# Kernel optimization log

Measured on AMD Instinct MI355X. Metric: run time of the kernel, lower is better.

## Reference

```python
"""One inference step (DEPTH layers) of a hybrid causal decoder trunk: HGRN2 gated linear
recurrence (state expansion) in parallel with a chunked causal gMLP spatial-gating mixer,
merged by per-channel sigmoid gates, followed by a gated ConvFFN; sandwich RMSNorm on every sub-layer.

Inputs:
  x_prompt       (BATCH, SEQ, D_MODEL)       new sequences, positions 0..SEQ-1
  x_sample       (DEC_BATCH, DEC_SEQ, D_MODEL) new tokens at positions PAST_LEN..PAST_LEN+DEC_SEQ-1
  state_hgrn     (DEPTH, DEC_BATCH, H_A, DK_A, DV_A)   HGRN2 recurrent matrix state after PAST_LEN tokens
  cache_ffn_conv (DEPTH, DEC_BATCH, CONV_W-1, 2*D_FF)  last CONV_W-1 up-projected FFN rows
  weights (stacked over DEPTH; lb_param has DEPTH+1 rows)
Output tuple:
  (y_prompt          (BATCH, SEQ, D_MODEL),
   y_sample          (DEC_BATCH, DEC_SEQ, D_MODEL),
   new_state_hgrn_prompt (DEPTH, BATCH, H_A, DK_A, DV_A),
   new_state_hgrn_sample (DEPTH, DEC_BATCH, H_A, DK_A, DV_A),
   new_conv_prompt   (DEPTH, BATCH, CONV_W-1, 2*D_FF),
   new_conv_sample   (DEPTH, DEC_BATCH, CONV_W-1, 2*D_FF),
   new_gmlp_v_sample (DEPTH, DEC_BATCH, DEC_SEQ, D_B))   normalised v rows of the chunk opened at PAST_LEN
"""
import jax, jax.numpy as jnp
from jax import lax
import numpy as np

D_MODEL = 1024
BATCH = 8
SEQ = 2048
DEPTH = 1
DEC_BATCH = 128
DEC_SEQ = 4

H_A = 8
DK_A = 128
DV_A = 64
D_QA = H_A * DK_A
D_VA = H_A * DV_A
HGRN_CHUNK = 64
H_B = 4
CH_B = 128
D_B = H_B * CH_B
CHUNK = 128
D_FF = 2816
CONV_W = 3
EPS = 1e-6

SIZES = (D_QA, D_QA, D_VA, D_VA, D_B, D_B, D_MODEL, D_MODEL)
D_IN = sum(SIZES)
SPLIT_IDX = tuple(int(s) for s in np.cumsum(SIZES)[:-1])


def rms_norm(x, g):
    xf = x.astype(jnp.float32)
    y = xf * lax.rsqrt(jnp.mean(xf * xf, axis=-1, keepdims=True) + EPS)
    return (y * g.astype(jnp.float32)).astype(x.dtype)


def layer_norm(x, g, b):
    xf = x.astype(jnp.float32)
    mu = jnp.mean(xf, axis=-1, keepdims=True)
    xc = xf - mu
    y = xc * lax.rsqrt(jnp.mean(xc * xc, axis=-1, keepdims=True) + EPS)
    return (y * g.astype(jnp.float32) + b.astype(jnp.float32)).astype(x.dtype)


def hgrn2_chunk(S, q, k, i, logf):
    C = q.shape[-2]
    b = jnp.cumsum(logf, axis=-2)
    causal = jnp.tril(jnp.ones((C, C), dtype=bool))
    diff = b[..., :, None, :] - b[..., None, :, :]
    decay = jnp.exp(jnp.where(causal[:, :, None], diff, -jnp.inf))
    scores = jnp.einsum('bhtk,bhtsk,bhsk->bhts', q, decay, k)
    o = jnp.einsum('bhts,bhsv->bhtv', scores, i) + jnp.einsum('bhtk,bhkv->bhtv', q * jnp.exp(b), S)
    b_last = b[..., -1:, :]
    S_new = jnp.exp(b_last[..., 0, :])[..., None] * S + jnp.einsum('bhsk,bhsv->bhkv', k * jnp.exp(b_last - b), i)
    return S_new, o


def hgrn2_mixer(q, f_logit, i, S0, lb):
    B, L, _ = q.shape
    qf = jax.nn.silu(q.astype(jnp.float32))
    f = lb + (1.0 - lb) * jax.nn.sigmoid(f_logit.astype(jnp.float32))
    logf = jnp.log(f)
    k = 1.0 - f
    heads = lambda t, d: t.reshape(B, L, H_A, d).transpose(0, 2, 1, 3)
    qh, kh, lfh = heads(qf, DK_A), heads(k, DK_A), heads(logf, DK_A)
    ih = heads(i.astype(jnp.float32), DV_A)
    C = HGRN_CHUNK if L % HGRN_CHUNK == 0 else L
    nc = L // C
    to_chunks = lambda t: jnp.moveaxis(t.reshape(B, H_A, nc, C, t.shape[-1]), 2, 0)
    S_fin, o = lax.scan(lambda S, xs: hgrn2_chunk(S, *xs), S0.astype(jnp.float32),
                        (to_chunks(qh), to_chunks(kh), to_chunks(ih), to_chunks(lfh)))
    o = jnp.moveaxis(o, 0, 2).reshape(B, H_A, L, DV_A).transpose(0, 2, 1, 3)
    return o, S_fin


def chunk_spatial_gate(u, vn, w_s, b_s):
    B, L, _ = u.shape
    c = min(L, CHUNK)
    n = L // c
    vg = vn.reshape(B, n, c, H_B, CH_B)
    w = jnp.tril(w_s[:, :c, :c])
    s = jnp.einsum('gts,bnsgc->bntgc', w, vg) + b_s[:, :c].T[None, None, :, :, None]
    return u * s.reshape(B, L, D_B)


def decoder_layer(x, S0, conv_prev, lb, mix_pre_g, w_in, hgrn_norm_g, gmlp_ln_g, gmlp_ln_b, w_s, b_s,
                  w_pa, w_pb, w_o, mix_post_g, ffn_pre_g, w_up, conv_w, conv_b, w_down, ffn_post_g):
    B, L, _ = x.shape
    xn = rms_norm(x, mix_pre_g)
    z = xn @ w_in
    q, f_logit, i, og, u, v, ga, gb = jnp.split(z, SPLIT_IDX, axis=-1)
    oa, S_new = hgrn2_mixer(q, f_logit, i, S0, lb)
    oa = rms_norm(oa.astype(x.dtype), hgrn_norm_g) * jax.nn.silu(og.reshape(B, L, H_A, DV_A))
    oa = oa.reshape(B, L, D_VA)
    vn = layer_norm(jax.nn.gelu(v), gmlp_ln_g, gmlp_ln_b)
    ob = chunk_spatial_gate(jax.nn.gelu(u), vn, w_s, b_s)
    h = jax.nn.sigmoid(ga) * (oa @ w_pa) + jax.nn.sigmoid(gb) * (ob @ w_pb)
    x = x + rms_norm(h @ w_o, mix_post_g)
    xn = rms_norm(x, ffn_pre_g)
    up = xn @ w_up
    hp = jnp.concatenate([conv_prev.astype(up.dtype), up], axis=1)
    conv = conv_b + sum(conv_w[j] * hp[:, j:j + L] for j in range(CONV_W))
    gate, val = jnp.split(conv, 2, axis=-1)
    x = x + rms_norm((jax.nn.gelu(gate) * val) @ w_down, ffn_post_g)
    return x, S_new, hp[:, -(CONV_W - 1):], vn


def setup_inputs(seed: int = 0) -> dict:
    key = jax.random.key(seed)
    ks = jax.random.split(key, 24)
    nrm = lambda k, shape, s: jax.random.normal(k, shape, jnp.float32) * s
    gain = lambda k, shape: 1.0 + 0.05 * jax.random.normal(k, shape, jnp.float32)
    return {
        'x_prompt': nrm(ks[0], (BATCH, SEQ, D_MODEL), 1.0),
        'x_sample': nrm(ks[1], (DEC_BATCH, DEC_SEQ, D_MODEL), 1.0),
        'state_hgrn': nrm(ks[2], (DEPTH, DEC_BATCH, H_A, DK_A, DV_A), 0.5),
        'cache_ffn_conv': nrm(ks[3], (DEPTH, DEC_BATCH, CONV_W - 1, 2 * D_FF), 1.0),
        'lb_param': nrm(ks[4], (DEPTH + 1, D_QA), 0.1),
        'mix_pre_g': gain(ks[5], (DEPTH, D_MODEL)),
        'w_in': nrm(ks[6], (DEPTH, D_MODEL, D_IN), D_MODEL ** -0.5),
        'hgrn_norm_g': gain(ks[7], (DEPTH, DV_A)),
        'gmlp_ln_g': gain(ks[8], (DEPTH, D_B)),
        'gmlp_ln_b': nrm(ks[9], (DEPTH, D_B), 0.02),
        'w_s': nrm(ks[10], (DEPTH, H_B, CHUNK, CHUNK), CHUNK ** -0.5),
        'b_s': 1.0 + nrm(ks[11], (DEPTH, H_B, CHUNK), 0.1),
        'w_pa': nrm(ks[12], (DEPTH, D_VA, D_MODEL), D_VA ** -0.5),
        'w_pb': nrm(ks[13], (DEPTH, D_B, D_MODEL), D_B ** -0.5),
        'w_o': nrm(ks[14], (DEPTH, D_MODEL, D_MODEL), D_MODEL ** -0.5),
        'mix_post_g': gain(ks[15], (DEPTH, D_MODEL)),
        'ffn_pre_g': gain(ks[16], (DEPTH, D_MODEL)),
        'w_up': nrm(ks[17], (DEPTH, D_MODEL, 2 * D_FF), D_MODEL ** -0.5),
        'conv_w': nrm(ks[18], (DEPTH, CONV_W, 2 * D_FF), CONV_W ** -0.5),
        'conv_b': nrm(ks[19], (DEPTH, 2 * D_FF), 0.02),
        'w_down': nrm(ks[20], (DEPTH, D_FF, D_MODEL), D_FF ** -0.5),
        'ffn_post_g': gain(ks[21], (DEPTH, D_MODEL)),
    }


def reference(x_prompt, x_sample, state_hgrn, cache_ffn_conv, lb_param, mix_pre_g, w_in, hgrn_norm_g,
              gmlp_ln_g, gmlp_ln_b, w_s, b_s, w_pa, w_pb, w_o, mix_post_g, ffn_pre_g, w_up, conv_w,
              conv_b, w_down, ffn_post_g):
    lb_all = jnp.cumsum(jax.nn.softmax(lb_param.astype(jnp.float32), axis=0), axis=0)
    yp, ys = x_prompt, x_sample
    sp_l, ss_l, cp_l, cs_l, vs_l = [], [], [], [], []
    S_zero = jnp.zeros((x_prompt.shape[0], H_A, DK_A, DV_A), jnp.float32)
    conv_zero = jnp.zeros((x_prompt.shape[0], CONV_W - 1, 2 * D_FF), x_prompt.dtype)
    for l in range(DEPTH):
        w = (mix_pre_g[l], w_in[l], hgrn_norm_g[l], gmlp_ln_g[l], gmlp_ln_b[l], w_s[l], b_s[l],
             w_pa[l], w_pb[l], w_o[l], mix_post_g[l], ffn_pre_g[l], w_up[l], conv_w[l], conv_b[l],
             w_down[l], ffn_post_g[l])
        yp, sp, cp, _ = decoder_layer(yp, S_zero, conv_zero, lb_all[l], *w)
        ys, ss, cs, vs = decoder_layer(ys, state_hgrn[l], cache_ffn_conv[l], lb_all[l], *w)
        sp_l.append(sp); ss_l.append(ss); cp_l.append(cp); cs_l.append(cs); vs_l.append(vs)
    return (yp, ys, jnp.stack(sp_l), jnp.stack(ss_l), jnp.stack(cp_l), jnp.stack(cs_l), jnp.stack(vs_l))
```

## Files before the change

kernel.hip:

```cpp
#include <hip/hip_runtime.h>
#include <cstdio>
#include <cstdint>
namespace pg8 {
#define PG8_LAS __attribute__((address_space(3)))
typedef unsigned short bf16_t;
typedef short bf16x8 __attribute__((ext_vector_type(8)));
typedef float f32x4 __attribute__((ext_vector_type(4)));
typedef unsigned u32x4 __attribute__((ext_vector_type(4)));
constexpr int BM = 256, BK = 64, HALF = 128, HTB = HALF * BK * 2  , STAGE_BYTES = 8 * HTB, NXCD = 8, WGM = 8;

__host__ __device__ __forceinline__ int lds_byte(int r, int c) { const int st = (r >> 4) * 2 + (c >> 5), rr = r & 15, cc = c & 31, ob = rr * 64 + cc * 2; return st * 1024 + (ob ^ (((ob >> 9) & 1) << 5)); }
__host__ __device__ __forceinline__ void stage_rc(int b, int& R, int& C) { const int st = b / 1024, sb = b % 1024, swz = sb ^ (((sb >> 9) & 1) << 5); R = (st >> 1) * 16 + swz / 64; C = (st & 1) * 32 + (swz % 64) / 2; }
__host__ __device__ __forceinline__ int perm32(int rho) { const int n = rho >> 4, i = rho & 15; return 8 * (i >> 2) + 4 * n + (i & 3); }

struct Unit { int pm, pn; };
struct Gemm { const bf16_t* A; const bf16_t* Bt; int M, N, K, lda; };

struct StaticOrder {
    int nM, nN, nwg, G, c;
    __host__ __device__ void init(int M, int N, int G_, int c_) { nM = M / BM; nN = N / BM; nwg = nM * nN; G = G_; c = c_; }
    __host__ __device__ bool next(int i, Unit& u) const {
        const long L = (long)i * G + c; if (L >= nwg) return false;
        int wgid = (int)L; { const int q = nwg / NXCD, r = nwg % NXCD, xcd = wgid % NXCD, off = wgid / NXCD; wgid = (xcd < r ? xcd * (q + 1) : r * (q + 1) + (xcd - r) * q) + off; }
        const int nig = WGM * nN, gid = wgid / nig, fm = gid * WGM, gsz = (nM - fm) < WGM ? (nM - fm) : WGM;
// ... 249 lines not shown
        else if (pn < 8) { if (u.pm < 64) run_hgrn(acc, u, wr, wc, fr, fq); else run<1>(acc, u, wr, wc, fr, fq); }
        else if (pn < 10) run<2>(acc, u, wr, wc, fr, fq);
        else if (pn < 12) run<0>(acc, u, wr, wc, fr, fq);
        else if (pn < 16) run<3>(acc, u, wr, wc, fr, fq);
        else run<4>(acc, u, wr, wc, fr, fq);
    }
};
struct EpiGateF32 {
    static constexpr bool PERM = true, AFTER_DRAIN = false;
    float* C; const bf16_t* Z; int gcol;
    __device__ __forceinline__ void operator()(const f32x4 (&acc)[2][2][4][2], const Unit& u, int wr, int wc, int fr, int fq) const {
        const int row0 = u.pm * BM + wr * 64 + fr, col0 = u.pn * BM + wc * 32 + 8 * fq;
#pragma unroll
        for (int ai = 0; ai < 2; ++ai)
#pragma unroll
            for (int m = 0; m < 4; ++m) { const size_t r = (size_t)(row0 + ai * HALF + m * 16);
#pragma unroll
                for (int bj = 0; bj < 2; ++bj) { const u32x4 gw = *(const u32x4*)(Z + r * 6144 + gcol + col0 + bj * HALF);
                    const f32x4 a = acc[ai][bj][m][0], b = acc[ai][bj][m][1];
                    f32x4 o0, o1; o0[0] = a[0] * bf_lo(gw.x); o0[1] = a[1] * bf_hi(gw.x); o0[2] = a[2] * bf_lo(gw.y); o0[3] = a[3] * bf_hi(gw.y);
                    o1[0] = b[0] * bf_lo(gw.z); o1[1] = b[1] * bf_hi(gw.z); o1[2] = b[2] * bf_lo(gw.w); o1[3] = b[3] * bf_hi(gw.w);
                    float* p = C + r * 1024 + col0 + bj * HALF; *(f32x4*)p = o0; *(f32x4*)(p + 4) = o1; } }
    }
};
struct EpiComb {
    static constexpr bool PERM = true, AFTER_DRAIN = false;
    bf16_t* H; const float* Hf; const bf16_t* Z; int gcol;
    __device__ __forceinline__ void operator()(const f32x4 (&acc)[2][2][4][2], const Unit& u, int wr, int wc, int fr, int fq) const {
        const int row0 = u.pm * BM + wr * 64 + fr, col0 = u.pn * BM + wc * 32 + 8 * fq;
#pragma unroll
        for (int ai = 0; ai < 2; ++ai)
#pragma unroll
            for (int m = 0; m < 4; ++m) { const size_t r = (size_t)(row0 + ai * HALF + m * 16);
#pragma unroll
                for (int bj = 0; bj < 2; ++bj) { const u32x4 gw = *(const u32x4*)(Z + r * 6144 + gcol + col0 + bj * HALF);
                    const float* hp = Hf + r * 1024 + col0 + bj * HALF; const f32x4 h0 = *(const f32x4*)hp, h1 = *(const f32x4*)(hp + 4);
                    const f32x4 a = acc[ai][bj][m][0], b = acc[ai][bj][m][1];
                    u32x4 w; w.x = cvt_pk_bf16(h0[0] + a[0] * bf_lo(gw.x), h0[1] + a[1] * bf_hi(gw.x)); w.y = cvt_pk_bf16(h0[2] + a[2] * bf_lo(gw.y), h0[3] + a[3] * bf_hi(gw.y));
                    w.z = cvt_pk_bf16(h1[0] + b[0] * bf_lo(gw.z), h1[1] + b[1] * bf_hi(gw.z)); w.w = cvt_pk_bf16(h1[2] + b[2] * bf_lo(gw.w), h1[3] + b[3] * bf_hi(gw.w));
                    *(u32x4*)(H + r * 1024 + col0 + bj * HALF) = w; } }
    }
};
}
constexpr int NWAVES = 8, NT = 512;
constexpr int MP = 16384, MS = 512, M = MP + MS;
constexpr int D = 1024, DIN = 6144, FF = 2816, FF2 = 5632;
constexpr int ZQ = 0, ZF = 1024, ZI = 2048, ZOG = 2560, ZU = 3072, ZV = 3584, ZGA = 4096, ZGB = 5120;
constexpr float EPS = 1e-6f;
constexpr size_t O_YP = 0, O_YS = 16777216, O_SP = 17301504, O_SS = 17825792, O_CP = 26214400, O_CS = 26304512, O_VS = 27746304, O_END = 28008448;
constexpr size_t MiB = 1u << 20, KiB = 1u << 10;
constexpr size_t WS_CTL = 0, CTL_ZERO_BYTES = 1 * MiB;
constexpr size_t WS_WIN = 1 * MiB, WS_WPA = 13 * MiB, WS_WPB = 14 * MiB, WS_WO = 15 * MiB, WS_WUP = 17 * MiB, WS_WDN = 28 * MiB;
constexpr size_t WS_LB = 33 * MiB + 512 * KiB;
constexpr size_t WS_XN = 34 * MiB;
constexpr size_t WS_Z = 67 * MiB;
constexpr size_t WS_OA = 265 * MiB, WS_OB = 281 * MiB + 512 * KiB;
constexpr size_t WS_HF = 298 * MiB;
constexpr size_t WS_H = 364 * MiB;
constexpr size_t WS_Y = 67 * MiB;
constexpr size_t WS_UP = 133 * MiB;
constexpr size_t WS_G = 314 * MiB + 512 * KiB;
constexpr size_t WS_END = 406 * MiB;
constexpr int CW_BAR = 4096;

constexpr int RING_OFF = 0, RING_BYTES = 131072;
constexpr int LDSCTL_OFF = RING_BYTES, MISC_OFF = LDSCTL_OFF + 320;
constexpr int AUX_OFF = RING_BYTES + 1024;
constexpr int LDS_BYTES = 147456;

#define GAS __attribute__((address_space(1)))
#define LAS __attribute__((address_space(3)))
typedef unsigned short bf16;
typedef unsigned v4u __attribute__((ext_vector_type(4)));
typedef unsigned v2u __attribute__((ext_vector_type(2)));
typedef float f32x4 __attribute__((ext_vector_type(4)));
#define LDS_WAIT() asm volatile("s_waitcnt lgkmcnt(0)" ::: "memory")
__device__ __forceinline__ unsigned f2bf(float f) { unsigned u = __builtin_bit_cast(unsigned, f); return (u + 0x7fffu + ((u >> 16) & 1u)) >> 16; }
__device__ __forceinline__ unsigned pk2(float lo, float hi) { return f2bf(lo) | (f2bf(hi) << 16); }
__device__ __forceinline__ float bf2f(unsigned short h) { return __uint_as_float(((unsigned)h) << 16); }
__device__ __forceinline__ float bflo(unsigned w) { return __uint_as_float(w << 16); }
__device__ __forceinline__ float bfhi(unsigned w) { return __uint_as_float(w & 0xffff0000u); }
__device__ __forceinline__ float wave_sum(float v) {
#pragma unroll
    for (int o = 1; o < 64; o <<= 1) v += __shfl_xor(v, o);
    return v;
}

#define XB_TMO      128
#define XB_XCNT(j)  (256  + 64 * (j))
#define XB_XSUB(j)  (1280 + 64 * (j))
#define XB_XGEN(j)  (2304 + 64 * (j))
#define XB_TOP      3328
#define XB_TOPGEN   3392
#define XCD_BAR_WORDS 3456
#define XB_SPIN_CAP (1u << 18)
__device__ __forceinline__ unsigned xb_ld(unsigned* p)              { return __hip_atomic_load(p, __ATOMIC_RELAXED, __HIP_MEMORY_SCOPE_AGENT); }
__device__ __forceinline__ unsigned xb_add(unsigned* p, unsigned v) { return __hip_atomic_fetch_add(p, v, __ATOMIC_RELAXED, __HIP_MEMORY_SCOPE_AGENT); }
__device__ __forceinline__ unsigned xb_xcc_id() { return (unsigned)__builtin_amdgcn_s_getreg((3 << 11) | 20) & 0xFu; }
#define XB_SPIN(cond, bar) do { unsigned _sp = 0; while (cond) { __builtin_amdgcn_s_sleep(1); \
    if ((++_sp & 255u) == 0u) { if (xb_ld(&(bar)[XB_TMO])) break; if (_sp > XB_SPIN_CAP) { atomicAdd(&(bar)[XB_TMO], 1u); break; } } } } while (0)
struct XcdBarrier { unsigned* bar; unsigned x; volatile LAS unsigned* st; };
__device__ __forceinline__ XcdBarrier xcd_barrier_post(unsigned* bar, volatile LAS unsigned* st) {
    XcdBarrier b; b.bar = bar; b.x = xb_xcc_id(); b.st = st;
    if (threadIdx.x == 0) (void)xb_add(&bar[XB_XCNT(b.x)], 1u);
    return b;
}
// ... 209 lines not shown
        for (int e = 0; e < 8; ++e) { g2[e] = g1[e]; g1[e] = g0[e]; v2[e] = v1[e]; v1[e] = v0[e]; }
    }
}
typedef short bf16x8v __attribute__((ext_vector_type(8)));
typedef short s16x4 __attribute__((ext_vector_type(4)));
constexpr int HC_PQ = 272, HC_PI = 144;
constexpr int HC_Q0 = 0, HC_KH0 = 17408, HC_I0 = 34816, HC_P0 = 44032, HC_D0 = 53248, HC_BUF = 53760;
constexpr int HC_KT = 2 * HC_BUF, HC_SSQ = HC_KT + 17408, HC_END = HC_SSQ + 1024;
static_assert(HC_END <= RING_BYTES, "HGRN LDS map");
#define HC_BAR() do { asm volatile("s_waitcnt lgkmcnt(0)" ::: "memory"); __builtin_amdgcn_s_barrier(); asm volatile("" ::: "memory"); } while (0)
__device__ __forceinline__ unsigned mul_bf2(unsigned a, unsigned b) { return pg8::cvt_pk_bf16(bflo(a) * bflo(b), bfhi(a) * bfhi(b)); }

struct HcRegs { v4u q[4], e[4], kt[4], kh[4], iv[2]; };
__device__ __forceinline__ void hc_load(HcRegs& R, const bf16* Z, const bf16* ZX, int grow0, int h, int ptid) {
#pragma unroll
    for (int j = 0; j < 4; ++j) { const int id = ptid + 256 * j, row = id >> 4, pc = id & 15; const size_t gr = (size_t)(grow0 + row);
        R.q[j] = *(const GAS v4u*)(Z + gr * DIN + ZQ + 128 * h + 8 * pc); R.e[j] = *(const GAS v4u*)(Z + gr * DIN + ZF + 128 * h + 8 * pc);
        R.kt[j] = *(const GAS v4u*)(ZX + gr * 2048 + 128 * h + 8 * pc); R.kh[j] = *(const GAS v4u*)(ZX + gr * 2048 + 1024 + 128 * h + 8 * pc); }
#pragma unroll
    for (int j = 0; j < 2; ++j) { const int id = ptid + 256 * j, row = id >> 3, pc = id & 7; R.iv[j] = *(const GAS v4u*)(Z + (size_t)(grow0 + row) * DIN + ZI + 64 * h + 8 * pc); }
}
__device__ __forceinline__ void hc_write(const HcRegs& R, LAS unsigned char* lds, LAS unsigned char* Bx, int ptid) {
#pragma unroll
    for (int j = 0; j < 4; ++j) { const int id = ptid + 256 * j, row = id >> 4, pc = id & 15;
        v4u qt; qt.x = mul_bf2(R.q[j].x, R.e[j].x); qt.y = mul_bf2(R.q[j].y, R.e[j].y); qt.z = mul_bf2(R.q[j].z, R.e[j].z); qt.w = mul_bf2(R.q[j].w, R.e[j].w);
        *(LAS v4u*)(Bx + HC_Q0 + row * HC_PQ + pc * 16) = qt;
        *(LAS v4u*)(lds + HC_KT + row * HC_PQ + pc * 16) = R.kt[j];
        *(LAS v4u*)(Bx + HC_KH0 + row * HC_PQ + pc * 16) = R.kh[j];
        if (row == 63) { LAS f32x4* dp = (LAS f32x4*)(Bx + HC_D0 + pc * 32);
            dp[0] = (f32x4){bflo(R.e[j].x), bfhi(R.e[j].x), bflo(R.e[j].y), bfhi(R.e[j].y)}; dp[1] = (f32x4){bflo(R.e[j].z), bfhi(R.e[j].z), bflo(R.e[j].w), bfhi(R.e[j].w)}; } }
#pragma unroll
    for (int j = 0; j < 2; ++j) { const int id = ptid + 256 * j, row = id >> 3, pc = id & 7; *(LAS v4u*)(Bx + HC_I0 + row * HC_PI + pc * 16) = R.iv[j]; }
}
__device__ __forceinline__ void hc_pcomp(LAS unsigned char* lds, LAS unsigned char* Bx, int pw, int c, int g) {
    const int ti = pw, t = 16 * ti + c;
#pragma unroll
    for (int si = 0; si < 4; ++si) { f32x4 acc = {0.f, 0.f, 0.f, 0.f};
        if (si <= ti) {
#pragma unroll
            for (int k4 = 0; k4 < 4; ++k4) { const bf16x8v a = *(const LAS bf16x8v*)(lds + HC_KT + (16 * si + c) * HC_PQ + (32 * k4 + 8 * g) * 2);
                const bf16x8v bq = *(const LAS bf16x8v*)(Bx + HC_Q0 + (16 * ti + c) * HC_PQ + (32 * k4 + 8 * g) * 2);
                acc = __builtin_amdgcn_mfma_f32_16x16x32_bf16(a, bq, acc, 0, 0, 0); } }
        const int s0 = 16 * si + 4 * g;
        v2u w; w.x = pg8::cvt_pk_bf16(s0 <= t ? acc[0] : 0.f, s0 + 1 <= t ? acc[1] : 0.f); w.y = pg8::cvt_pk_bf16(s0 + 2 <= t ? acc[2] : 0.f, s0 + 3 <= t ? acc[3] : 0.f);
        *(LAS v2u*)(Bx + HC_P0 + t * HC_PI + s0 * 2) = w; }
}
__device__ __forceinline__ bf16x8v hc_tr8(const LAS unsigned char* p, int rowpitch4) {
    const s16x4 v0 = __builtin_amdgcn_ds_read_tr16_b64_v4i16((LAS s16x4*)p), v1 = __builtin_amdgcn_ds_read_tr16_b64_v4i16((LAS s16x4*)(p + rowpitch4));
    return __builtin_shufflevector(v0, v1, 0, 1, 2, 3, 4, 5, 6, 7);
}
struct HcCons { f32x4 S[8]; f32x4 O[4]; float gs[16]; };
__device__ __forceinline__ void hc_main(HcCons& K, LAS unsigned char* lds, LAS unsigned char* Bx, int w, int c, int g, int q, int p, const bf16* Z, int grow0, int h) {
    const int vs = 16 * w;
#pragma unroll
    for (int mt = 0; mt < 4; ++mt)
#pragma unroll
        for (int r = 0; r < 4; ++r) K.gs[4 * mt + r] = bf2f(Z[(size_t)(grow0 + 16 * mt + 4 * g + r) * DIN + ZOG + 64 * h + vs + c]);
    bf16x8v bI[2];
#pragma unroll
    for (int ks = 0; ks < 2; ++ks) bI[ks] = hc_tr8(Bx + HC_I0 + (32 * ks + 8 * g + q) * HC_PI + (vs + 4 * p) * 2, 4 * HC_PI);
#pragma unroll
    for (int mt = 0; mt < 4; ++mt) { K.O[mt] = (f32x4){0.f, 0.f, 0.f, 0.f};
#pragma unroll
        for (int ks = 0; ks < 2; ++ks) { const bf16x8v a = *(const LAS bf16x8v*)(Bx + HC_P0 + (16 * mt + c) * HC_PI + (32 * ks + 8 * g) * 2);
            K.O[mt] = __builtin_amdgcn_mfma_f32_16x16x32_bf16(a, bI[ks], K.O[mt], 0, 0, 0); } }
#pragma unroll
    for (int k4 = 0; k4 < 4; ++k4) {
        v4u sb; sb.x = pg8::cvt_pk_bf16(K.S[2 * k4][0], K.S[2 * k4][1]); sb.y = pg8::cvt_pk_bf16(K.S[2 * k4][2], K.S[2 * k4][3]);
        sb.z = pg8::cvt_pk_bf16(K.S[2 * k4 + 1][0], K.S[2 * k4 + 1][1]); sb.w = pg8::cvt_pk_bf16(K.S[2 * k4 + 1][2], K.S[2 * k4 + 1][3]);
        const bf16x8v bS = __builtin_bit_cast(bf16x8v, sb);
#pragma unroll
        for (int mt = 0; mt < 4; ++mt) { const LAS unsigned char* qp = Bx + HC_Q0 + (16 * mt + c) * HC_PQ + (32 * k4 + 4 * g) * 2;
            const v2u a0 = *(const LAS v2u*)qp, a1 = *(const LAS v2u*)(qp + 32);
            const bf16x8v a = __builtin_bit_cast(bf16x8v, (v4u){a0.x, a0.y, a1.x, a1.y});
            K.O[mt] = __builtin_amdgcn_mfma_f32_16x16x32_bf16(a, bS, K.O[mt], 0, 0, 0); } }
#pragma unroll
    for (int kt = 0; kt < 8; ++kt) { const f32x4 d4 = *(const LAS f32x4*)(Bx + HC_D0 + (16 * kt + 4 * g) * 4); K.S[kt] = K.S[kt] * d4;
#pragma unroll
        for (int ks = 0; ks < 2; ++ks) { const bf16x8v a = hc_tr8(Bx + HC_KH0 + (32 * ks + 8 * g + q) * HC_PQ + (16 * kt + 4 * p) * 2, 4 * HC_PQ);
            K.S[kt] = __builtin_amdgcn_mfma_f32_16x16x32_bf16(a, bI[ks], K.S[kt], 0, 0, 0); } }
    LAS float* ssq = (LAS float*)(lds + HC_SSQ);
#pragma unroll
    for (int mt = 0; mt < 4; ++mt)
#pragma unroll
        for (int r = 0; r < 4; ++r) { float s = K.O[mt][r] * K.O[mt][r]; s += __shfl_xor(s, 1); s += __shfl_xor(s, 2); s += __shfl_xor(s, 4); s += __shfl_xor(s, 8);
            if (c == 0) ssq[w * 64 + 16 * mt + 4 * g + r] = s; }
}
__device__ __forceinline__ void hc_epi(const HcCons& K, LAS unsigned char* lds, int w, int c, int g, int grow0, int h, bf16* OA, float gn) {
    const LAS float* ssq = (const LAS float*)(lds + HC_SSQ); const int vs = 16 * w;
#pragma unroll
    for (int mt = 0; mt < 4; ++mt)
#pragma unroll
        for (int r = 0; r < 4; ++r) { const int t = 16 * mt + 4 * g + r; const float ss = (ssq[t] + ssq[64 + t]) + (ssq[128 + t] + ssq[192 + t]);
            const float rn = 1.0f / sqrtf(ss * (1.f / 64.f) + EPS);
            OA[(size_t)(grow0 + t) * 512 + 64 * h + vs + c] = (bf16)f2bf(K.O[mt][r] * rn * gn * K.gs[4 * mt + r]); }
}
__device__ __forceinline__ void hgrn_chunked(LAS unsigned char* lds, const bf16* Z, const bf16* ZX, int b, int h, float* Sout, bf16* OA, const float* ng, int tid) {
    const int lane = tid & 63, wave = __builtin_amdgcn_readfirstlane(tid >> 6);
    const int c = lane & 15, g = lane >> 4, q = (lane & 15) >> 2, p = lane & 3;
    const int rowbase = b * 2048; constexpr int NCH = 32;
    if (wave >= 4) {
        const int ptid = tid - 256, pw = wave - 4;
        HcRegs RA, RB;
        hc_load(RA, Z, ZX, rowbase, h, ptid);
        hc_load(RB, Z, ZX, rowbase + 64, h, ptid);
        hc_write(RA, lds, lds, ptid);
        HC_BAR();
        hc_pcomp(lds, lds, pw, c, g);
        hc_load(RA, Z, ZX, rowbase + 128, h, ptid);
        HC_BAR();
        for (int ch = 0; ch < NCH; ch += 2) {
            hc_write(RB, lds, lds + HC_BUF, ptid);
            HC_BAR();
            hc_pcomp(lds, lds + HC_BUF, pw, c, g);
            if (ch + 3 < NCH) hc_load(RB, Z, ZX, rowbase + 64 * (ch + 3), h, ptid);
            HC_BAR();
            if (ch + 2 < NCH) hc_write(RA, lds, lds, ptid);
            HC_BAR();
            if (ch + 2 < NCH) hc_pcomp(lds, lds, pw, c, g);
            if (ch + 4 < NCH) hc_load(RA, Z, ZX, rowbase + 64 * (ch + 4), h, ptid);
            HC_BAR();
        }
    } else {
        const int w = wave; const float gn = ng[16 * w + c];
        HcCons K;
#pragma unroll
        for (int kt = 0; kt < 8; ++kt) K.S[kt] = (f32x4){0.f, 0.f, 0.f, 0.f};
        HC_BAR();
        HC_BAR();
        for (int ch = 0; ch < NCH; ch += 2) {
            hc_main(K, lds, lds, w, c, g, q, p, Z, rowbase + 64 * ch, h);
            HC_BAR();
            hc_epi(K, lds, w, c, g, rowbase + 64 * ch, h, OA, gn);
            HC_BAR();
            hc_main(K, lds, lds + HC_BUF, w, c, g, q, p, Z, rowbase + 64 * (ch + 1), h);
            HC_BAR();
            hc_epi(K, lds, w, c, g, rowbase + 64 * (ch + 1), h, OA, gn);
            HC_BAR();
        }
#pragma unroll
        for (int kt = 0; kt < 8; ++kt)
#pragma unroll
            for (int r = 0; r < 4; ++r) Sout[(size_t)(16 * kt + 4 * g + r) * 64 + 16 * w + c] = K.S[kt][r];
    }
    __syncthreads();
}
struct Args { const float* in[22]; float* out; unsigned char* ws; };
__global__ void __launch_bounds__(NWAVES * 64, 2) mk_fwd(Args args) {
    extern __shared__ __attribute__((aligned(16))) unsigned char lds[];
    LAS unsigned char* L = (LAS unsigned char*)lds;
    volatile LAS unsigned* MISC = (volatile LAS unsigned*)(L + MISC_OFF);
    const int tid = threadIdx.x, lane = tid & 63, wave = __builtin_amdgcn_readfirstlane(tid >> 6);
    const int G = gridDim.x, bx = blockIdx.x;
    const int vcu = (G % 8 == 0) ? (bx % 8) * (G / 8) + bx / 8 : bx;
    unsigned char* ws = args.ws;
    for (int u = tid; u < (LDS_BYTES - LDSCTL_OFF) / 4; u += NT) ((LAS unsigned*)(L + LDSCTL_OFF))[u] = 0u;
    __syncthreads();
    XcdBarrier bar = xcd_barrier_post((unsigned*)(ws + WS_CTL) + CW_BAR, MISC + 8);

    const float* x_prompt = args.in[0]; const float* x_sample = args.in[1]; const float* state_hgrn = args.in[2]; const float* cache_conv = args.in[3];
    const float* lb_param = args.in[4]; const float* mix_pre_g = args.in[5]; const float* w_in = args.in[6]; const float* hgrn_norm_g = args.in[7];
    const float* gmlp_ln_g = args.in[8]; const float* gmlp_ln_b = args.in[9]; const float* w_s = args.in[10]; const float* b_s = args.in[11];
    const float* w_pa = args.in[12]; const float* w_pb = args.in[13]; const float* w_o = args.in[14]; const float* mix_post_g = args.in[15];
    const float* ffn_pre_g = args.in[16]; const float* w_up = args.in[17]; const float* conv_w = args.in[18]; const float* conv_b = args.in[19];
    const float* w_down = args.in[20]; const float* ffn_post_g = args.in[21];
    float* out = args.out;
    bf16* WinT = (bf16*)(ws + WS_WIN); bf16* WpaT = (bf16*)(ws + WS_WPA); bf16* WpbT = (bf16*)(ws + WS_WPB); bf16* WoT = (bf16*)(ws + WS_WO);
    bf16* WupT = (bf16*)(ws + WS_WUP); bf16* WdnT = (bf16*)(ws + WS_WDN); float* LB = (float*)(ws + WS_LB);
    bf16* XN = (bf16*)(ws + WS_XN); bf16* Z = (bf16*)(ws + WS_Z); bf16* OA = (bf16*)(ws + WS_OA); bf16* OB = (bf16*)(ws + WS_OB);
    float* HF = (float*)(ws + WS_HF); bf16* H = (bf16*)(ws + WS_H); float* Y = (float*)(ws + WS_Y); bf16* UP = (bf16*)(ws + WS_UP); bf16* GG = (bf16*)(ws + WS_G);
    bf16* ZX = (bf16*)out;
    float* X1 = out;

    {
        LAS float* scr = (LAS float*)(L + RING_OFF + wave * 16384);
        const int gw = vcu * NWAVES + wave, NGW = G * NWAVES;
        constexpr int I_IN = (D / 64) * (DIN / 32), I_PA = (512 / 64) * (D / 32), I_O = (D / 64) * (D / 32), I_UP = (D / 64) * (FF2 / 32), I_DN = (FF / 64) * (D / 32);
        constexpr int NITEMS = I_IN + 2 * I_PA + I_O + I_UP + I_DN;
        for (int it = gw; it < NITEMS; it += NGW) {
            int r = it;
            if (r < I_IN) { p0_transpose_item(w_in, DIN, WinT, D, 0, scr, r, lane); continue; } r -= I_IN;
            if (r < I_PA) { p0_transpose_item(w_pa, D, WpaT, 512, 0, scr, r, lane); continue; } r -= I_PA;
            if (r < I_PA) { p0_transpose_item(w_pb, D, WpbT, 512, 0, scr, r, lane); continue; } r -= I_PA;
            if (r < I_O) { p0_transpose_item(w_o, D, WoT, D, 0, scr, r, lane); continue; } r -= I_O;
            if (r < I_UP) { p0_transpose_item(w_up, FF2, WupT, D, 0, scr, r, lane); continue; } r -= I_UP;
            p0_transpose_item(w_down, D, WdnT, FF, 0, scr, r, lane);
        }
        for (int m = gw; m < M; m += NGW) { const float* xr = (m < MP) ? x_prompt + (size_t)m * D : x_sample + (size_t)(m - MP) * D; rms_row_to_bf16(xr, mix_pre_g, XN + (size_t)m * D, lane); }
        if (bx == 0) for (int k = tid; k < 1024; k += NT) LB[k] = 1.0f / (1.0f + __expf(lb_param[1024 + k] - lb_param[k]));
    }
    xcd_barrier(bar);

    { pg8::Gemm g{XN, WinT, M, DIN, D, D}; pg8::StaticOrder S; S.init(M, DIN, G, bx); pg8::EpiZ E{Z, LB, ZX};
      pg8::gemm_phase<pg8::EpiZ, pg8::StaticOrder, true, true>(L + RING_OFF, g, S, E); }
    xcd_barrier(bar);

    if (bx < 64) {
        const int b = bx >> 3, h = bx & 7;
        hgrn_chunked(L, Z, ZX, b, h, out + O_SP + (size_t)bx * 8192, OA, hgrn_norm_g, tid);
    } else {
        for (int it = bx - 64; it < 512 + 1024 + 128; it += G - 64) {
            if (it < 512) { const int b = it >> 6, n = (it >> 2) & 15, g = it & 3; gmlp_prompt_item(L, Z, b * 2048 + n * 128, g, gmlp_ln_g, gmlp_ln_b, w_s, b_s, OB, tid); }
            else if (it < 1536) { const int i2 = it - 512, sb = i2 >> 3, h = i2 & 7;
                hgrn_recurrent(L, Z, MP + 4 * sb, 4, h, state_hgrn + (size_t)i2 * 8192, out + O_SS + (size_t)i2 * 8192, OA, hgrn_norm_g, tid); }
            else gmlp_sample_item(L, Z, it - 1536, gmlp_ln_g, gmlp_ln_b, w_s, b_s, OB, out + O_VS, tid);
        }
    }
    xcd_barrier(bar);

    { pg8::Gemm g{OA, WpaT, M, D, 512, 512}; pg8::StaticOrder S; S.init(M, D, G, bx); pg8::EpiGateF32 E{HF, Z, ZGA};
      pg8::gemm_phase<pg8::EpiGateF32, pg8::StaticOrder, true, true>(L + RING_OFF, g, S, E); }
    xcd_barrier(bar);
    { pg8::Gemm g{OB, WpbT, M, D, 512, 512}; pg8::StaticOrder S; S.init(M, D, G, bx); pg8::EpiComb E{H, HF, Z, ZGB};
      pg8::gemm_phase<pg8::EpiComb, pg8::StaticOrder, true, true>(L + RING_OFF, g, S, E); }
    xcd_barrier(bar);
    { pg8::Gemm g{H, WoT, M, D, D, D}; pg8::StaticOrder S; S.init(M, D, G, bx); pg8::EpiF32 E{Y, D};
      pg8::gemm_phase<pg8::EpiF32, pg8::StaticOrder, true, true>(L + RING_OFF, g, S, E); }
    xcd_barrier(bar);
    {
        const int gw = bx * NWAVES + wave, NGW = G * NWAVES;
        for (int m = gw; m < M; m += NGW) {
            const float* xr = (m < MP) ? x_prompt + (size_t)m * D : x_sample + (size_t)(m - MP) * D;
            const GAS f32x4* yr = (const GAS f32x4*)(Y + (size_t)m * D) + lane; const GAS f32x4* xv = (const GAS f32x4*)xr + lane;
            f32x4 y[4]; float s = 0.f;
#pragma unroll
            for (int j = 0; j < 4; ++j) { y[j] = yr[64 * j]; s += (y[j].x * y[j].x + y[j].y * y[j].y) + (y[j].z * y[j].z + y[j].w * y[j].w); }
            const float r = 1.0f / sqrtf(wave_sum(s) * (1.f / D) + EPS); float s2 = 0.f;
            GAS f32x4* x1r = (GAS f32x4*)(X1 + (size_t)m * D) + lane;
#pragma unroll
            for (int j = 0; j < 4; ++j) { const f32x4 gg = ((const GAS f32x4*)mix_post_g)[lane + 64 * j]; const f32x4 xx = xv[64 * j];
                y[j].x = xx.x + y[j].x * r * gg.x; y[j].y = xx.y + y[j].y * r * gg.y; y[j].z = xx.z + y[j].z * r * gg.z; y[j].w = xx.w + y[j].w * r * gg.w;
                x1r[64 * j] = y[j]; s2 += (y[j].x * y[j].x + y[j].y * y[j].y) + (y[j].z * y[j].z + y[j].w * y[j].w); }
            const float r2 = 1.0f / sqrtf(wave_sum(s2) * (1.f / D) + EPS);
            GAS v2u* o8 = (GAS v2u*)(XN + (size_t)m * D) + lane;
#pragma unroll
            for (int j = 0; j < 4; ++j) { const f32x4 gg = ((const GAS f32x4*)ffn_pre_g)[lane + 64 * j]; v2u o; o.x = pk2(y[j].x * r2 * gg.x, y[j].y * r2 * gg.y); o.y = pk2(y[j].z * r2 * gg.z, y[j].w * r2 * gg.w); o8[64 * j] = o; }
        }
    }
    xcd_barrier(bar);
    { pg8::Gemm g{XN, WupT, M, FF2, D, D}; pg8::StaticOrder S; S.init(M, FF2, G, bx); pg8::EpiBf16<0> E{UP, FF2, nullptr, 0, 0, 1.f};
      pg8::gemm_phase<pg8::EpiBf16<0>, pg8::StaticOrder, true, true>(L + RING_OFF, g, S, E); }
    xcd_barrier(bar);
    for (int it = bx; it < (M / 16) * (FF / 8) / NT; it += G) { const int idx = it * NT + tid; conv_gate_item(UP, cache_conv, conv_w, conv_b, GG, out + O_CP, out + O_CS, idx / (FF / 8), idx % (FF / 8)); }
    xcd_barrier(bar);
    { pg8::Gemm g{GG, WdnT, M, D, FF, FF}; pg8::StaticOrder S; S.init(M, D, G, bx); pg8::EpiF32 E{Y, D};
      pg8::gemm_phase<pg8::EpiF32, pg8::StaticOrder, true, true>(L + RING_OFF, g, S, E); }
    xcd_barrier(bar);
    {
        const int gw = bx * NWAVES + wave, NGW = G * NWAVES;
        const bool bad = xb_ld((unsigned*)(ws + WS_CTL) + CW_BAR + XB_TMO) != 0u;
        for (int m = gw; m < M; m += NGW) {
            const GAS f32x4* yr = (const GAS f32x4*)(Y + (size_t)m * D) + lane; GAS f32x4* x1r = (GAS f32x4*)(X1 + (size_t)m * D) + lane;
            f32x4 y[4]; float s = 0.f;
#pragma unroll
            for (int j = 0; j < 4; ++j) { y[j] = yr[64 * j]; s += (y[j].x * y[j].x + y[j].y * y[j].y) + (y[j].z * y[j].z + y[j].w * y[j].w); }
            float r = 1.0f / sqrtf(wave_sum(s) * (1.f / D) + EPS); if (bad) r = __builtin_nanf("");
#pragma unroll
            for (int j = 0; j < 4; ++j) { const f32x4 gg = ((const GAS f32x4*)ffn_post_g)[lane + 64 * j]; f32x4 xx = x1r[64 * j];
// ... 24 lines not shown
```

Before: 1.241 ms.

## Rework HGRN chunked pipeline, per-wave sample recurrence, and MFMA gMLP with pre-masked weights

The prompt HGRN chunk loop changes from a two-buffer unrolled schedule with two register sets to a single-register ping-pong, and its norm reduction now uses DPP row shifts with a vectorised LDS layout and rsq. Sample-side HGRN recurrence moves from one workgroup per (sample, head) item to one wave per item, holding the 128x64 state column in registers. The gMLP prompt spatial mixing becomes a new MFMA kernel that reads a causally pre-masked bf16 copy of w_s, built in the setup phase, and skips upper-triangle k-steps. This aims to cut the imbalance and latency of the mixer phase, at the cost of heavy register use (128 floats of state per lane) and an extra workspace buffer.

```diff
diff --git a/kernel.hip b/kernel.hip
--- a/kernel.hip
+++ b/kernel.hip
@@ -325,6 +325,7 @@
 constexpr size_t WS_CTL = 0, CTL_ZERO_BYTES = 1 * MiB;
 constexpr size_t WS_WIN = 1 * MiB, WS_WPA = 13 * MiB, WS_WPB = 14 * MiB, WS_WO = 15 * MiB, WS_WUP = 17 * MiB, WS_WDN = 28 * MiB;
 constexpr size_t WS_LB = 33 * MiB + 512 * KiB;
+constexpr size_t WS_WSB = 33 * MiB + 576 * KiB;
 constexpr size_t WS_XN = 34 * MiB;
 constexpr size_t WS_Z = 67 * MiB;
 constexpr size_t WS_OA = 265 * MiB, WS_OB = 281 * MiB + 512 * KiB;
@@ -640,10 +641,11 @@
 struct HcCons { f32x4 S[8]; f32x4 O[4]; float gs[16]; };
 __device__ __forceinline__ void hc_main(HcCons& K, LAS unsigned char* lds, LAS unsigned char* Bx, int w, int c, int g, int q, int p, const bf16* Z, int grow0, int h) {
     const int vs = 16 * w;
-#pragma unroll
-    for (int mt = 0; mt < 4; ++mt)
-#pragma unroll
-        for (int r = 0; r < 4; ++r) K.gs[4 * mt + r] = bf2f(Z[(size_t)(grow0 + 16 * mt + 4 * g + r) * DIN + ZOG + 64 * h + vs + c]);
+    { const bf16* zc = Z + (size_t)grow0 * DIN + ZOG + 64 * h; const unsigned lo = (unsigned)(4 * g) * DIN + vs + c;
+#pragma unroll
+      for (int mt = 0; mt < 4; ++mt)
+#pragma unroll
+        for (int r = 0; r < 4; ++r) K.gs[4 * mt + r] = bf2f(zc[lo + (unsigned)(16 * mt + r) * DIN]); }
     bf16x8v bI[2];
 #pragma unroll
     for (int ks = 0; ks < 2; ++ks) bI[ks] = hc_tr8(Bx + HC_I0 + (32 * ks + 8 * g + q) * HC_PI + (vs + 4 * p) * 2, 4 * HC_PI);
@@ -667,21 +669,26 @@
 #pragma unroll
         for (int ks = 0; ks < 2; ++ks) { const bf16x8v a = hc_tr8(Bx + HC_KH0 + (32 * ks + 8 * g + q) * HC_PQ + (16 * kt + 4 * p) * 2, 4 * HC_PQ);
             K.S[kt] = __builtin_amdgcn_mfma_f32_16x16x32_bf16(a, bI[ks], K.S[kt], 0, 0, 0); } }
-    LAS float* ssq = (LAS float*)(lds + HC_SSQ);
+    float sq[16];
 #pragma unroll
     for (int mt = 0; mt < 4; ++mt)
 #pragma unroll
-        for (int r = 0; r < 4; ++r) { float s = K.O[mt][r] * K.O[mt][r]; s += __shfl_xor(s, 1); s += __shfl_xor(s, 2); s += __shfl_xor(s, 4); s += __shfl_xor(s, 8);
-            if (c == 0) ssq[w * 64 + 16 * mt + 4 * g + r] = s; }
+        for (int r = 0; r < 4; ++r) { float s = K.O[mt][r] * K.O[mt][r]; s += pg8::row_shr<1>(s); s += pg8::row_shr<2>(s); s += pg8::row_shr<4>(s); s += pg8::row_shr<8>(s); sq[4 * mt + r] = s; }
+    if (c == 15) { LAS float* ssq = (LAS float*)(lds + HC_SSQ);
+#pragma unroll
+        for (int mt = 0; mt < 4; ++mt)
+#pragma unroll
+            for (int r = 0; r < 4; ++r) ssq[(16 * mt + 4 * g + r) * 4 + w] = sq[4 * mt + r]; }
 }
 __device__ __forceinline__ void hc_epi(const HcCons& K, LAS unsigned char* lds, int w, int c, int g, int grow0, int h, bf16* OA, float gn) {
-    const LAS float* ssq = (const LAS float*)(lds + HC_SSQ); const int vs = 16 * w;
+    const LAS f32x4* ssq = (const LAS f32x4*)(lds + HC_SSQ); const int vs = 16 * w;
+    bf16* oc = OA + (size_t)grow0 * 512 + 64 * h; const unsigned lo = (unsigned)(4 * g) * 512 + vs + c;
 #pragma unroll
     for (int mt = 0; mt < 4; ++mt)
 #pragma unroll
-        for (int r = 0; r < 4; ++r) { const int t = 16 * mt + 4 * g + r; const float ss = (ssq[t] + ssq[64 + t]) + (ssq[128 + t] + ssq[192 + t]);
-            const float rn = 1.0f / sqrtf(ss * (1.f / 64.f) + EPS);
-            OA[(size_t)(grow0 + t) * 512 + 64 * h + vs + c] = (bf16)f2bf(K.O[mt][r] * rn * gn * K.gs[4 * mt + r]); }
+        for (int r = 0; r < 4; ++r) { const f32x4 p4 = ssq[16 * mt + 4 * g + r]; const float ss = (p4[0] + p4[1]) + (p4[2] + p4[3]);
+            const float rn = __builtin_amdgcn_rsqf(ss * (1.f / 64.f) + EPS);
+            oc[lo + (unsigned)(16 * mt + r) * 512] = (bf16)f2bf(K.O[mt][r] * rn * gn * K.gs[4 * mt + r]); }
 }
 __device__ __forceinline__ void hgrn_chunked(LAS unsigned char* lds, const bf16* Z, const bf16* ZX, int b, int h, float* Sout, bf16* OA, const float* ng, int tid) {
     const int lane = tid & 63, wave = __builtin_amdgcn_readfirstlane(tid >> 6);
@@ -689,24 +696,18 @@
     const int rowbase = b * 2048; constexpr int NCH = 32;
     if (wave >= 4) {
         const int ptid = tid - 256, pw = wave - 4;
-        HcRegs RA, RB;
-        hc_load(RA, Z, ZX, rowbase, h, ptid);
-        hc_load(RB, Z, ZX, rowbase + 64, h, ptid);
-        hc_write(RA, lds, lds, ptid);
+        HcRegs R;
+        hc_load(R, Z, ZX, rowbase, h, ptid);
+        hc_write(R, lds, lds, ptid);
+        hc_load(R, Z, ZX, rowbase + 64, h, ptid);
         HC_BAR();
         hc_pcomp(lds, lds, pw, c, g);
-        hc_load(RA, Z, ZX, rowbase + 128, h, ptid);
         HC_BAR();
-        for (int ch = 0; ch < NCH; ch += 2) {
-            hc_write(RB, lds, lds + HC_BUF, ptid);
+        for (int ch = 0; ch < NCH; ++ch) {
+            LAS unsigned char* Bn = lds + ((ch + 1) & 1) * HC_BUF;
+            if (ch + 1 < NCH) { hc_write(R, lds, Bn, ptid); if (ch + 2 < NCH) hc_load(R, Z, ZX, rowbase + 64 * (ch + 2), h, ptid); }
             HC_BAR();
-            hc_pcomp(lds, lds + HC_BUF, pw, c, g);
-            if (ch + 3 < NCH) hc_load(RB, Z, ZX, rowbase + 64 * (ch + 3), h, ptid);
-            HC_BAR();
-            if (ch + 2 < NCH) hc_write(RA, lds, lds, ptid);
-            HC_BAR();
-            if (ch + 2 < NCH) hc_pcomp(lds, lds, pw, c, g);
-            if (ch + 4 < NCH) hc_load(RA, Z, ZX, rowbase + 64 * (ch + 4), h, ptid);
+            if (ch + 1 < NCH) hc_pcomp(lds, Bn, pw, c, g);
             HC_BAR();
         }
     } else {
@@ -716,21 +717,102 @@
         for (int kt = 0; kt < 8; ++kt) K.S[kt] = (f32x4){0.f, 0.f, 0.f, 0.f};
         HC_BAR();
         HC_BAR();
-        for (int ch = 0; ch < NCH; ch += 2) {
-            hc_main(K, lds, lds, w, c, g, q, p, Z, rowbase + 64 * ch, h);
+        for (int ch = 0; ch < NCH; ++ch) {
+            LAS unsigned char* Bc = lds + (ch & 1) * HC_BUF;
+            hc_main(K, lds, Bc, w, c, g, q, p, Z, rowbase + 64 * ch, h);
             HC_BAR();
             hc_epi(K, lds, w, c, g, rowbase + 64 * ch, h, OA, gn);
             HC_BAR();
-            hc_main(K, lds, lds + HC_BUF, w, c, g, q, p, Z, rowbase + 64 * (ch + 1), h);
-            HC_BAR();
-            hc_epi(K, lds, w, c, g, rowbase + 64 * (ch + 1), h, OA, gn);
-            HC_BAR();
         }
 #pragma unroll
         for (int kt = 0; kt < 8; ++kt)
 #pragma unroll
             for (int r = 0; r < 4; ++r) Sout[(size_t)(16 * kt + 4 * g + r) * 64 + 16 * w + c] = K.S[kt][r];
     }
+    __syncthreads();
+}
+
+__device__ __forceinline__ void hgrn_sample_wave(LAS unsigned char* wl, const bf16* Z, int sb, int h, const float* S0, float* Sout, bf16* OA, const float* ng, int lane) {
+    LAS float* Lq = (LAS float*)wl; LAS float* Lf = Lq + 512;
+    const int row0 = MP + 4 * sb;
+    float S[128];
+#pragma unroll
+    for (int k = 0; k < 128; ++k) S[k] = S0[(size_t)k * 64 + lane];
+    float iv[4], gs[4];
+#pragma unroll
+    for (int t = 0; t < 4; ++t) { const bf16* zr = Z + (size_t)(row0 + t) * DIN;
+        Lq[t * 128 + lane] = bf2f(zr[ZQ + 128 * h + lane]); Lq[t * 128 + 64 + lane] = bf2f(zr[ZQ + 128 * h + 64 + lane]);
+        Lf[t * 128 + lane] = __expf(bf2f(zr[ZF + 128 * h + lane])); Lf[t * 128 + 64 + lane] = __expf(bf2f(zr[ZF + 128 * h + 64 + lane]));
+        iv[t] = bf2f(zr[ZI + 64 * h + lane]); gs[t] = bf2f(zr[ZOG + 64 * h + lane]); }
+    LDS_WAIT(); asm volatile("" ::: "memory");
+    float o[4] = {0.f, 0.f, 0.f, 0.f};
+#pragma unroll
+    for (int k4 = 0; k4 < 32; ++k4) {
+#pragma unroll
+        for (int t = 0; t < 4; ++t) { const f32x4 f4 = *(const LAS f32x4*)(Lf + t * 128 + 4 * k4), q4 = *(const LAS f32x4*)(Lq + t * 128 + 4 * k4);
+#pragma unroll
+            for (int e = 0; e < 4; ++e) { const float f = f4[e]; S[4 * k4 + e] = f * S[4 * k4 + e] + (1.0f - f) * iv[t]; o[t] += q4[e] * S[4 * k4 + e]; } } }
+    const float gn = ng[lane];
+#pragma unroll
+    for (int t = 0; t < 4; ++t) { const float r = 1.0f / sqrtf(wave_sum(o[t] * o[t]) * (1.f / 64.f) + EPS);
+        OA[(size_t)(row0 + t) * 512 + 64 * h + lane] = (bf16)f2bf(o[t] * r * gn * gs[t]); }
+#pragma unroll
+    for (int k = 0; k < 128; ++k) Sout[(size_t)k * 64 + lane] = S[k];
+    LDS_WAIT(); asm volatile("" ::: "memory");
+}
+constexpr int GM_P = 272, GM_VN = 0, GM_W = 34816;
+__device__ __forceinline__ void gmlp_prompt_bng(LAS unsigned char* lds, const bf16* Z, int r0, int g, const float* lng, const float* lnb, const bf16* WSB, const float* bs, bf16* OB, int tid) {
+    const int lane = tid & 63, w = __builtin_amdgcn_readfirstlane(tid >> 6);
+    const int c = lane & 15, g4 = lane >> 4, q = (lane & 15) >> 2, p = lane & 3;
+    const int prow = tid >> 4, pc = tid & 15;
+    float mean[4], rstd[4];
+    {
+        v4u vr[16];
+#pragma unroll
+        for (int j = 0; j < 16; ++j) vr[j] = *(const GAS v4u*)(Z + (size_t)(r0 + prow + 32 * (j >> 2)) * DIN + ZV + 128 * (j & 3) + 8 * pc);
+#pragma unroll
+        for (int jr = 0; jr < 4; ++jr) { float s = 0.f, qq = 0.f;
+#pragma unroll
+            for (int gq = 0; gq < 4; ++gq) { const v4u x = vr[4 * jr + gq];
+                const float a0 = bflo(x.x), a1 = bfhi(x.x), a2 = bflo(x.y), a3 = bfhi(x.y), a4 = bflo(x.z), a5 = bfhi(x.z), a6 = bflo(x.w), a7 = bfhi(x.w);
+                s += ((a0 + a1) + (a2 + a3)) + ((a4 + a5) + (a6 + a7)); qq += ((a0 * a0 + a1 * a1) + (a2 * a2 + a3 * a3)) + ((a4 * a4 + a5 * a5) + (a6 * a6 + a7 * a7)); }
+            s += __shfl_xor(s, 1); qq += __shfl_xor(qq, 1); s += __shfl_xor(s, 2); qq += __shfl_xor(qq, 2); s += __shfl_xor(s, 4); qq += __shfl_xor(qq, 4); s += __shfl_xor(s, 8); qq += __shfl_xor(qq, 8);
+            mean[jr] = s * (1.f / 512.f); const float var = qq * (1.f / 512.f) - mean[jr] * mean[jr]; rstd[jr] = 1.0f / sqrtf(fmaxf(var, 0.f) + EPS); }
+    }
+    asm volatile("" ::: "memory");
+    {
+        const f32x4 ga = *(const GAS f32x4*)(lng + 128 * g + 8 * pc), gb = *(const GAS f32x4*)(lng + 128 * g + 8 * pc + 4);
+        const f32x4 ba = *(const GAS f32x4*)(lnb + 128 * g + 8 * pc), bb = *(const GAS f32x4*)(lnb + 128 * g + 8 * pc + 4);
+        v4u xg[4];
+#pragma unroll
+        for (int jr = 0; jr < 4; ++jr) xg[jr] = *(const GAS v4u*)(Z + (size_t)(r0 + prow + 32 * jr) * DIN + ZV + 128 * g + 8 * pc);
+#pragma unroll
+        for (int jr = 0; jr < 4; ++jr) { const v4u x = xg[jr]; const float m_ = mean[jr], r_ = rstd[jr];
+            v4u o; o.x = pg8::cvt_pk_bf16((bflo(x.x) - m_) * r_ * ga[0] + ba[0], (bfhi(x.x) - m_) * r_ * ga[1] + ba[1]); o.y = pg8::cvt_pk_bf16((bflo(x.y) - m_) * r_ * ga[2] + ba[2], (bfhi(x.y) - m_) * r_ * ga[3] + ba[3]);
+            o.z = pg8::cvt_pk_bf16((bflo(x.z) - m_) * r_ * gb[0] + bb[0], (bfhi(x.z) - m_) * r_ * gb[1] + bb[1]); o.w = pg8::cvt_pk_bf16((bflo(x.w) - m_) * r_ * gb[2] + bb[2], (bfhi(x.w) - m_) * r_ * gb[3] + bb[3]);
+            *(LAS v4u*)(lds + GM_VN + (prow + 32 * jr) * GM_P + pc * 16) = o; }
+#pragma unroll
+        for (int j2 = 0; j2 < 4; ++j2) { const int id = tid + 512 * j2, t = id >> 4, wp = id & 15;
+            *(LAS v4u*)(lds + GM_W + t * GM_P + wp * 16) = *(const GAS v4u*)(WSB + (size_t)g * 16384 + t * 128 + 8 * wp); }
+    }
+    const size_t orow = (size_t)(r0 + 16 * w + c);
+    v2u gu[8];
+#pragma unroll
+    for (int ct = 0; ct < 8; ++ct) gu[ct] = *(const GAS v2u*)(Z + orow * DIN + ZU + 128 * g + 16 * ct + 4 * g4);
+    const float bsv = bs[g * 128 + 16 * w + c];
+    __syncthreads();
+    const int nks = (16 * w + 15) / 32 + 1;
+    f32x4 acc[8];
+#pragma unroll
+    for (int ct = 0; ct < 8; ++ct) acc[ct] = (f32x4){0.f, 0.f, 0.f, 0.f};
+    for (int ks = 0; ks < nks; ++ks) {
+        const bf16x8v bW = *(const LAS bf16x8v*)(lds + GM_W + (16 * w + c) * GM_P + (32 * ks + 8 * g4) * 2);
+#pragma unroll
+        for (int ct = 0; ct < 8; ++ct) { const bf16x8v aV = hc_tr8(lds + GM_VN + (32 * ks + 8 * g4 + q) * GM_P + (16 * ct + 4 * p) * 2, 4 * GM_P);
+            acc[ct] = __builtin_amdgcn_mfma_f32_16x16x32_bf16(aV, bW, acc[ct], 0, 0, 0); } }
+#pragma unroll
+    for (int ct = 0; ct < 8; ++ct) { v2u o; o.x = pg8::cvt_pk_bf16(bflo(gu[ct].x) * (acc[ct][0] + bsv), bfhi(gu[ct].x) * (acc[ct][1] + bsv)); o.y = pg8::cvt_pk_bf16(bflo(gu[ct].y) * (acc[ct][2] + bsv), bfhi(gu[ct].y) * (acc[ct][3] + bsv));
+        *(GAS v2u*)(OB + orow * 512 + 128 * g + 16 * ct + 4 * g4) = o; }
     __syncthreads();
 }
 struct Args { const float* in[22]; float* out; unsigned char* ws; };
@@ -754,7 +836,7 @@
     const float* w_down = args.in[20]; const float* ffn_post_g = args.in[21];
     float* out = args.out;
     bf16* WinT = (bf16*)(ws + WS_WIN); bf16* WpaT = (bf16*)(ws + WS_WPA); bf16* WpbT = (bf16*)(ws + WS_WPB); bf16* WoT = (bf16*)(ws + WS_WO);
-    bf16* WupT = (bf16*)(ws + WS_WUP); bf16* WdnT = (bf16*)(ws + WS_WDN); float* LB = (float*)(ws + WS_LB);
+    bf16* WupT = (bf16*)(ws + WS_WUP); bf16* WdnT = (bf16*)(ws + WS_WDN); float* LB = (float*)(ws + WS_LB); bf16* WSB = (bf16*)(ws + WS_WSB);
     bf16* XN = (bf16*)(ws + WS_XN); bf16* Z = (bf16*)(ws + WS_Z); bf16* OA = (bf16*)(ws + WS_OA); bf16* OB = (bf16*)(ws + WS_OB);
     float* HF = (float*)(ws + WS_HF); bf16* H = (bf16*)(ws + WS_H); float* Y = (float*)(ws + WS_Y); bf16* UP = (bf16*)(ws + WS_UP); bf16* GG = (bf16*)(ws + WS_G);
     bf16* ZX = (bf16*)out;
@@ -775,6 +857,7 @@
             p0_transpose_item(w_down, D, WdnT, FF, 0, scr, r, lane);
         }
         for (int m = gw; m < M; m += NGW) { const float* xr = (m < MP) ? x_prompt + (size_t)m * D : x_sample + (size_t)(m - MP) * D; rms_row_to_bf16(xr, mix_pre_g, XN + (size_t)m * D, lane); }
+        if (bx >= 8 && bx < 24) for (int i = (bx - 8) * 4096 + tid; i < (bx - 7) * 4096; i += NT) { const int t = (i >> 7) & 127, s_ = i & 127; WSB[i] = (bf16)f2bf(s_ <= t ? w_s[i] : 0.f); }
         if (bx == 0) for (int k = tid; k < 1024; k += NT) LB[k] = 1.0f / (1.0f + __expf(lb_param[1024 + k] - lb_param[k]));
     }
     xcd_barrier(bar);
@@ -787,11 +870,12 @@
         const int b = bx >> 3, h = bx & 7;
         hgrn_chunked(L, Z, ZX, b, h, out + O_SP + (size_t)bx * 8192, OA, hgrn_norm_g, tid);
     } else {
-        for (int it = bx - 64; it < 512 + 1024 + 128; it += G - 64) {
-            if (it < 512) { const int b = it >> 6, n = (it >> 2) & 15, g = it & 3; gmlp_prompt_item(L, Z, b * 2048 + n * 128, g, gmlp_ln_g, gmlp_ln_b, w_s, b_s, OB, tid); }
-            else if (it < 1536) { const int i2 = it - 512, sb = i2 >> 3, h = i2 & 7;
-                hgrn_recurrent(L, Z, MP + 4 * sb, 4, h, state_hgrn + (size_t)i2 * 8192, out + O_SS + (size_t)i2 * 8192, OA, hgrn_norm_g, tid); }
-            else gmlp_sample_item(L, Z, it - 1536, gmlp_ln_g, gmlp_ln_b, w_s, b_s, OB, out + O_VS, tid);
+        { const int wi = (bx - 64) * NWAVES + wave; if (wi < 1024) { const int sb = wi >> 3, h = wi & 7;
+            hgrn_sample_wave(L + wave * 4096, Z, sb, h, state_hgrn + (size_t)wi * 8192, out + O_SS + (size_t)wi * 8192, OA, hgrn_norm_g, lane); } }
+        __syncthreads();
+        for (int it = bx - 64; it < 512 + 128; it += G - 64) {
+            if (it < 512) { const int b = it >> 6, n = (it >> 2) & 15, g = it & 3; gmlp_prompt_bng(L, Z, b * 2048 + n * 128, g, gmlp_ln_g, gmlp_ln_b, WSB, b_s, OB, tid); }
+            else gmlp_sample_item(L, Z, it - 512, gmlp_ln_g, gmlp_ln_b, w_s, b_s, OB, out + O_VS, tid);
         }
     }
     xcd_barrier(bar);
```

New measurement: 1.114 ms. 1.11x faster.
